# Kernel optimization log

Hardware: AMD Instinct MI355X
Metric: run time of the kernel (lower is better)

The kernel has to match this reference:

```python
"""Hybrid autoregressive decoder trunk, DEPTH layers.

Each layer has two sandwich-normalised sub-layers.
(1) Parallel-branch token mixing. h = RMSNorm(x) goes through ONE combined input projection whose columns are split among:
  A) HGRN2 gated linear recurrence (8 heads, key/state expansion 128, value 128), chunkwise form, with a per-layer lower-bounded forget gate and an output gate;
  B) multi-scale causal pooling (4 channel groups, trailing mean windows 2/4/8/16 minus the token), followed by a per-group linear map and a per-channel scale;
  C) differential attention (8 heads, two softmax maps per head with ALiBi and a learned lambda, sub-layer RMSNorm);
  plus three D_MODEL-wide sigmoid gate vectors.
  Each branch is projected to D_MODEL, the branches are merged as sum_k sigmoid(gate_k) * branch_k, and then one output projection is applied.
(2) SwiGLU FFN.
Each sub-layer is x <- x + RMSNorm_post(sublayer(RMSNorm_pre(x))).
Input x: (BATCH, SEQ, D_MODEL) float32. Output: (BATCH, SEQ, D_MODEL).
"""
import math
import jax
import jax.numpy as jnp
from jax import lax

D_MODEL = 4096
BATCH = 4
SEQ = 2048
DEPTH = 2

HG_HEADS = 8
HG_DK = 128
HG_DV = 128
HG_WIDTH = HG_HEADS * HG_DV
HG_CHUNK = 64
POOL_WINDOWS = (2, 4, 8, 16)
POOL_GROUPS = 4
POOL_GROUP_DIM = 256
POOL_WIDTH = POOL_GROUPS * POOL_GROUP_DIM
DA_HEADS = 8
DA_HEAD_DIM = 64
DA_VDIM = 2 * DA_HEAD_DIM
DA_WIDTH = DA_HEADS * DA_VDIM
Q_BLOCK = 128
N_BRANCH = 3
FFN_HIDDEN = -(-8 * D_MODEL // (3 * 256)) * 256
NORM_EPS = 1e-6

IN_SPLITS = (
    HG_HEADS * HG_DK,
    HG_HEADS * HG_DK,
    HG_WIDTH,
    HG_WIDTH,
    POOL_WIDTH,
    DA_HEADS * 2 * DA_HEAD_DIM,
    DA_HEADS * 2 * DA_HEAD_DIM,
    DA_WIDTH,
    N_BRANCH * D_MODEL,
)
IN_COLS = sum(IN_SPLITS)


def rms_norm(x, gain):
    xf = x.astype(jnp.float32)
    y = xf * lax.rsqrt(jnp.mean(xf * xf, axis=-1, keepdims=True) + NORM_EPS)
    return (y * gain.astype(jnp.float32)).astype(x.dtype)


def split_columns(proj):
    pieces, start = [], 0
    for size in IN_SPLITS:
        pieces.append(proj[..., start:start + size])
        start += size
    return pieces


def alibi_slopes(n_heads):
    return 2.0 ** (-8.0 * jnp.arange(1, n_heads + 1, dtype=jnp.float32) / n_heads)


def hgrn2_mixer(q, f_raw, v, g, lb, out_gain):
    """q, f_raw: (B,S,HG_HEADS*HG_DK); v, g: (B,S,HG_WIDTH); lb: (HG_HEADS*HG_DK,).
    S_t = diag(f_t) S_{t-1} + (1 - f_t) outer v_t ; o_t = S_t^T q_t, chunkwise."""
    B, S, _ = q.shape
    nc = S // HG_CHUNK
    f = lb.astype(jnp.float32) + (1.0 - lb.astype(jnp.float32)) * jax.nn.sigmoid(f_raw.astype(jnp.float32))
    log_f = jnp.log(f)
    k = 1.0 - f

    def to_chunks(t, d):
        return t.astype(jnp.float32).reshape(B, nc, HG_CHUNK, HG_HEADS, d).transpose(1, 0, 3, 2, 4)

    qc = to_chunks(q, HG_DK) * (HG_DK ** -0.5)
    kc = to_chunks(k, HG_DK)
    gc = to_chunks(log_f, HG_DK)
    vc = to_chunks(v, HG_DV)
    causal = jnp.tril(jnp.ones((HG_CHUNK, HG_CHUNK), dtype=bool))

    def chunk_step(state, inp):
        qb, kb, vb, gb = inp
        b = jnp.cumsum(gb, axis=2)
        o_inter = jnp.einsum('bhtk,bhkv->bhtv', qb * jnp.exp(b), state)
        diff = b[:, :, :, None, :] - b[:, :, None, :, :]
        decay = jnp.exp(jnp.where(causal[:, :, None], diff, -jnp.inf))
        scores = jnp.sum(qb[:, :, :, None, :] * kb[:, :, None, :, :] * decay, axis=-1)
        o_intra = jnp.einsum('bhts,bhsv->bhtv', scores, vb)
        b_last = b[:, :, -1:, :]
        new_state = jnp.exp(b_last[:, :, 0, :])[..., None] * state + jnp.einsum(
            'bhsk,bhsv->bhkv', kb * jnp.exp(b_last - b), vb)
        return new_state, o_inter + o_intra

    state0 = jnp.zeros((B, HG_HEADS, HG_DK, HG_DV), jnp.float32)
    _, o = lax.scan(chunk_step, state0, (qc, kc, vc, gc))
    o = o.transpose(1, 0, 3, 2, 4).reshape(B, S, HG_HEADS, HG_DV)
    o = o * lax.rsqrt(jnp.mean(o * o, axis=-1, keepdims=True) + NORM_EPS)
    o = o.reshape(B, S, HG_WIDTH) * out_gain.astype(jnp.float32)
    return (o * jax.nn.silu(g.astype(jnp.float32))).astype(q.dtype)


def pool_mixer(u, w_groups, scale):
    """u: (B,S,POOL_WIDTH). Per group: causal trailing mean over window w minus token."""
    B, S, _ = u.shape
    uf = u.astype(jnp.float32).reshape(B, S, POOL_GROUPS, POOL_GROUP_DIM)
    cs = jnp.concatenate([jnp.zeros((B, 1, POOL_GROUPS, POOL_GROUP_DIM), jnp.float32),
                          jnp.cumsum(uf, axis=1)], axis=1)
    t = jnp.arange(S)
    outs = []
    for j, w in enumerate(POOL_WINDOWS):
        start = jnp.maximum(t + 1 - w, 0)
        win_sum = cs[:, t + 1, j] - cs[:, start, j]
        count = (t + 1 - start).astype(jnp.float32)[None, :, None]
        outs.append(win_sum / count - uf[:, :, j])
    pooled = jnp.stack(outs, axis=2)
    mixed = jnp.einsum('bsgc,gcd->bsgd', pooled, w_groups.astype(jnp.float32))
    return (mixed.reshape(B, S, POOL_WIDTH) * scale.astype(jnp.float32)).astype(u.dtype)


def diff_attention(q, k, v, lam_params, subln_gain, lambda_init):
    """q, k: (B,S,DA_HEADS*2*DA_HEAD_DIM); v: (B,S,DA_WIDTH). Causal differential
    attention with ALiBi on both maps, swept over 128-query blocks."""
    B, S, _ = q.shape
    nb = S // Q_BLOCK
    qf = q.astype(jnp.float32).reshape(B, S, DA_HEADS, 2, DA_HEAD_DIM) * (DA_HEAD_DIM ** -0.5)
    kf = k.astype(jnp.float32).reshape(B, S, DA_HEADS, 2, DA_HEAD_DIM)
    vf = v.astype(jnp.float32).reshape(B, S, DA_HEADS, DA_VDIM)
    lp = lam_params.astype(jnp.float32)
    lam = jnp.exp(jnp.sum(lp[0] * lp[1])) - jnp.exp(jnp.sum(lp[2] * lp[3])) + lambda_init
    slopes = alibi_slopes(DA_HEADS)
    key_pos = jnp.arange(S)
    q_blocks = qf.reshape(B, nb, Q_BLOCK, DA_HEADS, 2, DA_HEAD_DIM).transpose(1, 0, 2, 3, 4, 5)

    def one_block(args):
        q_blk, blk = args
        q_pos = blk * Q_BLOCK + jnp.arange(Q_BLOCK)
        dist = (q_pos[:, None] - key_pos[None, :]).astype(jnp.float32)
        bias = -slopes[:, None, None] * dist
        s = jnp.einsum('bqhmd,bkhmd->bhmqk', q_blk, kf) + bias[None, :, None]
        s = jnp.where(dist >= 0, s, -jnp.inf)
        p = jax.nn.softmax(s, axis=-1)
        a = p[:, :, 0] - lam * p[:, :, 1]
        return jnp.einsum('bhqk,bkhv->bqhv', a, vf)

    o = lax.map(one_block, (q_blocks, jnp.arange(nb)))
    o = o.transpose(1, 0, 2, 3, 4).reshape(B, S, DA_HEADS, DA_VDIM)
    o = o * lax.rsqrt(jnp.mean(o * o, axis=-1, keepdims=True) + NORM_EPS) * subln_gain.astype(jnp.float32)
    o = o * (1.0 - lambda_init)
    return o.reshape(B, S, DA_WIDTH).astype(q.dtype)


def setup_inputs(seed: int = 0) -> dict:
    key = jax.random.key(seed)
    ks = jax.random.split(key, 20)
    L, D, F = DEPTH, D_MODEL, FFN_HIDDEN

    def nrm(k, shape, scale):
        return jax.random.normal(k, shape, jnp.float32) * scale

    def gain(k, shape):
        return 1.0 + 0.02 * jax.random.normal(k, shape, jnp.float32)

    return {
        "x": nrm(ks[0], (BATCH, SEQ, D), 1.0),
        "norm_mix_pre": gain(ks[1], (L, D)),
        "norm_mix_post": gain(ks[2], (L, D)),
        "norm_ffn_pre": gain(ks[3], (L, D)),
        "norm_ffn_post": gain(ks[4], (L, D)),
        "w_in": nrm(ks[5], (L, D, IN_COLS), D ** -0.5),
        "hgrn_lb_logits": nrm(ks[6], (L, HG_HEADS * HG_DK), 0.5),
        "hgrn_out_norm": gain(ks[7], (L, HG_WIDTH)),
        "pool_w": nrm(ks[8], (L, POOL_GROUPS, POOL_GROUP_DIM, POOL_GROUP_DIM), POOL_GROUP_DIM ** -0.5),
        "pool_scale": gain(ks[9], (L, POOL_WIDTH)),
        "diff_lambda": nrm(ks[10], (L, 4, DA_HEAD_DIM), 0.1),
        "diff_subln": gain(ks[11], (L, DA_VDIM)),
        "w_up_a": nrm(ks[12], (L, HG_WIDTH, D), HG_WIDTH ** -0.5),
        "w_up_b": nrm(ks[13], (L, POOL_WIDTH, D), POOL_WIDTH ** -0.5),
        "w_up_c": nrm(ks[14], (L, DA_WIDTH, D), DA_WIDTH ** -0.5),
        "w_out": nrm(ks[15], (L, D, D), D ** -0.5),
        "w_ffn_gate": nrm(ks[16], (L, D, F), D ** -0.5),
        "w_ffn_up": nrm(ks[17], (L, D, F), D ** -0.5),
        "w_ffn_down": nrm(ks[18], (L, F, D), F ** -0.5),
    }


def reference(x, norm_mix_pre, norm_mix_post, norm_ffn_pre, norm_ffn_post, w_in,
              hgrn_lb_logits, hgrn_out_norm, pool_w, pool_scale, diff_lambda, diff_subln,
              w_up_a, w_up_b, w_up_c, w_out, w_ffn_gate, w_ffn_up, w_ffn_down):
    B, S, D = x.shape
    lb_all = jnp.cumsum(jax.nn.softmax(hgrn_lb_logits.astype(jnp.float32), axis=0), axis=0)
    lb_all = lb_all - lb_all[0:1]
    for l in range(DEPTH):
        lambda_init = 0.8 - 0.6 * math.exp(-0.3 * l)
        h = rms_norm(x, norm_mix_pre[l])
        proj = h @ w_in[l]
        hq, hf, hv, hg, pu, dq, dk, dv, gate_logits = split_columns(proj)
        y_a = hgrn2_mixer(hq, hf, hv, hg, lb_all[l], hgrn_out_norm[l])
        y_b = pool_mixer(pu, pool_w[l], pool_scale[l])
        y_c = diff_attention(dq, dk, dv, diff_lambda[l], diff_subln[l], lambda_init)
        gates = jax.nn.sigmoid(gate_logits.astype(jnp.float32)).reshape(B, S, N_BRANCH, D)
        merged = (gates[:, :, 0] * (y_a @ w_up_a[l])
                  + gates[:, :, 1] * (y_b @ w_up_b[l])
                  + gates[:, :, 2] * (y_c @ w_up_c[l])).astype(x.dtype)
        x = x + rms_norm(merged @ w_out[l], norm_mix_post[l])
        h = rms_norm(x, norm_ffn_pre[l])
        ff = (jax.nn.silu(h @ w_ffn_gate[l]) * (h @ w_ffn_up[l])) @ w_ffn_down[l]
        x = x + rms_norm(ff, norm_ffn_post[l])
    return x
```

## Files before the change

kernel.hip:

```cpp
#include <hip/hip_runtime.h>
#include <hip/hip_bf16.h>
#include <cstdio>
#include <cstdint>
#include <cmath>

namespace pg8 {
#define PG8_LAS __attribute__((address_space(3)))
typedef unsigned short bf16_t;
typedef short bf16x8 __attribute__((ext_vector_type(8)));
typedef float f32x4 __attribute__((ext_vector_type(4)));
typedef float f32x2 __attribute__((ext_vector_type(2)));
typedef unsigned u32x4 __attribute__((ext_vector_type(4)));
typedef unsigned u32x2 __attribute__((ext_vector_type(2)));
constexpr int BM = 256, BK = 64, HALF = 128, HTB = HALF * BK * 2  , STAGE_BYTES = 8 * HTB, NXCD = 8, WGM = 8;

__host__ __device__ __forceinline__ int lds_byte(int r, int c) { const int st = (r >> 4) * 2 + (c >> 5), rr = r & 15, cc = c & 31, ob = rr * 64 + cc * 2; return st * 1024 + (ob ^ (((ob >> 9) & 1) << 5)); }
__host__ __device__ __forceinline__ void stage_rc(int b, int& R, int& C) { const int st = b / 1024, sb = b % 1024, swz = sb ^ (((sb >> 9) & 1) << 5); R = (st >> 1) * 16 + swz / 64; C = (st & 1) * 32 + (swz % 64) / 2; }
__host__ __device__ __forceinline__ int perm32(int rho) { const int n = rho >> 4, i = rho & 15; return 8 * (i >> 2) + 4 * n + (i & 3); }

struct Unit { int pm, pn, kind; const char* a; const char* b; };

struct TileOrder {
    int nM, nN, nwg, G, c;
    __device__ __forceinline__ void init(int nM_, int nN_, int G_, int c_) { nM = nM_; nN = nN_; nwg = nM * nN; G = G_; c = c_; }
// ... 613 lines not shown
        for (int i = 1; i < cnt; ++i) { float x[8]; unpack8(*(const GAS v4u*)(p - (size_t)i * NCOL), x);
#pragma unroll
            for (int j = 0; j < 8; ++j) sum[j] += x[j]; }
        const float inv = 1.0f / (float)cnt; float o[8];
#pragma unroll
        for (int j = 0; j < 8; ++j) o[j] = sum[j] * inv - cur[j];
        *(GAS v4u*)(WSP(bf16, WS_POOLED) + (size_t)row * 1024 + c8) = pack8(o);
    }
}
__device__ __forceinline__ void attn_combine_phase(Frame& F, const float* lp, const float* sub, float lambda_init) {
    const float lam = expf(wave_sum(lp[F.lane] * lp[64 + F.lane])) - expf(wave_sum(lp[128 + F.lane] * lp[192 + F.lane])) + lambda_init;
    bf16* yc = WSP(bf16, WS_Y) + (size_t)2 * M * 1024;
    const int gt = F.vcu * NTHR + F.tid, NGT = F.G * NTHR;
    for (int it = gt; it < M * 8 * 16; it += NGT) {
        const int l16 = it & 15, rh = it >> 4, h = rh & 7, row = rh >> 3, j = l16 >> 3, wcol = (l16 & 7) * 8;
        const bf16* o1 = WSP(bf16, WS_ATTO) + (size_t)row * 2048 + (h * 4 + j) * 64 + wcol;
        float a[8], b[8], d[8]; unpack8(*(const GAS v4u*)o1, a); unpack8(*(const GAS v4u*)(o1 + 128), b);
        float ss = 0.f;
#pragma unroll
        for (int k = 0; k < 8; ++k) { d[k] = a[k] - lam * b[k]; ss += d[k] * d[k]; }
        ss += xor_lane<1>(ss); ss += xor_lane<2>(ss); ss += xor_lane<4>(ss); ss += xor_lane<8>(ss);
        const float rstd = (1.0f / sqrtf(ss * (1.f / 128.f) + EPS)) * (1.0f - lambda_init);
#pragma unroll
        for (int k = 0; k < 8; ++k) d[k] = d[k] * rstd * sub[l16 * 8 + k];
        *(GAS v4u*)(yc + (size_t)row * 1024 + h * 128 + l16 * 8) = pack8(d);
    }
}

__device__ __forceinline__ void hg_gate(float z, float lb, float& logf_, float& k_) {
    z = fminf(fmaxf(z, -30.f), 30.f);
    const float e = expf(-z), sg = 1.0f / (1.0f + e), om = e * sg;
    logf_ = logf(lb + (1.0f - lb) * sg); k_ = (1.0f - lb) * om;
}
__device__ __forceinline__ void h1_unit(Frame& F, int layer, int u) {
    const int bh = u >> 5, c = u & 31, b = bh >> 3, h = bh & 7; const size_t r0 = (size_t)b * SEQ + c * 64;
    LAS float* gl = (LAS float*)(F.lds + RING_OFF); LAS float* kk = gl + 64 * 128; LAS float* vv = kk + 64 * 128;
    const float* lbp = WSP(float, WS_LB) + layer * 1024 + h * 128;
#pragma unroll
    for (int i = 0; i < 2; ++i) { const int vec = F.tid + NTHR * i, s = vec >> 4, k8 = (vec & 15) * 8;
        const bf16* pr = WSP(bf16, WS_PROJ) + (r0 + s) * NCOL + h * 128 + k8; float zf[8], zv[8];
        unpack8(*(const GAS v4u*)(pr + C_HF), zf); unpack8(*(const GAS v4u*)(pr + C_HV), zv);
#pragma unroll
        for (int j = 0; j < 8; ++j) { float lf, kq; hg_gate(zf[j], lbp[k8 + j], lf, kq); gl[s * 128 + k8 + j] = lf; kk[s * 128 + k8 + j] = kq; vv[s * 128 + k8 + j] = zv[j]; } }
    __syncthreads();
    if (F.tid < 128) { float a = 0.f; for (int s = 0; s < 64; ++s) { a += gl[s * 128 + F.tid]; gl[s * 128 + F.tid] = a; } }
    __syncthreads();
#pragma unroll
    for (int i = 0; i < 16; ++i) { const int idx = F.tid + NTHR * i, k = idx & 127; kk[idx] *= expf(gl[63 * 128 + k] - gl[idx]); }
    __syncthreads();
    { const int k = F.tid >> 2, vq = (F.tid & 3) * 32; f32x4 acc[8];
#pragma unroll
      for (int j = 0; j < 8; ++j) acc[j] = (f32x4){0.f, 0.f, 0.f, 0.f};
      for (int s = 0; s < 64; ++s) { const float a = kk[s * 128 + k]; const LAS f32x4* vp = (const LAS f32x4*)(vv + s * 128 + vq);
#pragma unroll
          for (int j = 0; j < 8; ++j) acc[j] += a * vp[j]; }
      GAS f32x4* lo = (GAS f32x4*)(WSP(float, WS_HGL) + ((size_t)u * 128 + k) * 128 + vq);
#pragma unroll
      for (int j = 0; j < 8; ++j) lo[j] = acc[j];
      if (F.tid < 128) WSP(float, WS_HGD)[(size_t)u * 128 + F.tid] = expf(gl[63 * 128 + F.tid]); }
    __syncthreads();
}
__device__ __forceinline__ void h2_phase(Frame& F) {
    const int gt = F.vcu * NTHR + F.tid, NGT = F.G * NTHR;
    for (int it = gt; it < 32 * 4096; it += NGT) {
        const int bh = it >> 12, e4 = it & 4095, k = e4 >> 5;
        f32x4 st = (f32x4){0.f, 0.f, 0.f, 0.f};
        for (int c = 0; c < 32; ++c) { const size_t u = (size_t)bh * 32 + c;
            *((GAS f32x4*)(WSP(float, WS_HGS) + u * 16384) + e4) = st;
            const float d = WSP(float, WS_HGD)[u * 128 + k]; const f32x4 lv = *((const GAS f32x4*)(WSP(float, WS_HGL) + u * 16384) + e4);
            st = d * st + lv; }
    }
}
__device__ __forceinline__ void h3_unit(Frame& F, int layer, int u, const float* hgnorm) {
    const int bh = u >> 5, c = u & 31, b = bh >> 3, h = bh & 7; const size_t r0 = (size_t)b * SEQ + c * 64;
    LAS float* qf = (LAS float*)(F.lds + RING_OFF); LAS float* kf = qf + 64 * 129; LAS float* bm = kf + 64 * 129; LAS float* Pm = bm + 64 * 129; LAS float* vv = kf;
    const float* lbp = WSP(float, WS_LB) + layer * 1024 + h * 128;
#pragma unroll
    for (int i = 0; i < 2; ++i) { const int vec = F.tid + NTHR * i, s = vec >> 4, k8 = (vec & 15) * 8;
        const bf16* pr = WSP(bf16, WS_PROJ) + (r0 + s) * NCOL + h * 128 + k8; float zf[8], zq[8];
        unpack8(*(const GAS v4u*)(pr + C_HF), zf); unpack8(*(const GAS v4u*)(pr + C_HQ), zq);
#pragma unroll
        for (int j = 0; j < 8; ++j) { float lf, kq; hg_gate(zf[j], lbp[k8 + j], lf, kq); bm[s * 129 + k8 + j] = lf; kf[s * 129 + k8 + j] = kq; qf[s * 129 + k8 + j] = zq[j]; } }
    __syncthreads();
    if (F.tid < 128) { float a = 0.f; for (int s = 0; s < 64; ++s) { a += bm[s * 129 + F.tid]; bm[s * 129 + F.tid] = a; } }
    __syncthreads();
    for (int i = 0; i < 8; ++i) { const int t = F.wave + 8 * i, s = F.lane; float p = 0.f;
        if (s <= t) { for (int k = 0; k < 128; ++k) p += qf[t * 129 + k] * kf[s * 129 + k] * expf(bm[t * 129 + k] - bm[s * 129 + k]); }
        Pm[t * 65 + s] = p; }
    __syncthreads();
#pragma unroll
    for (int i = 0; i < 16; ++i) { const int idx = F.tid + NTHR * i, s = idx >> 7, k = idx & 127; qf[s * 129 + k] *= expf(bm[s * 129 + k]); }
#pragma unroll
    for (int i = 0; i < 2; ++i) { const int vec = F.tid + NTHR * i, s = vec >> 4, k8 = (vec & 15) * 8; float zv[8];
        unpack8(*(const GAS v4u*)(WSP(bf16, WS_PROJ) + (r0 + s) * NCOL + C_HV + h * 128 + k8), zv);
#pragma unroll
        for (int j = 0; j < 8; ++j) vv[s * 128 + k8 + j] = zv[j]; }
    __syncthreads();
    { const int t = F.tid >> 3, vr = (F.tid & 7) * 16; f32x4 acc[4];
#pragma unroll
      for (int j = 0; j < 4; ++j) acc[j] = (f32x4){0.f, 0.f, 0.f, 0.f};
      const GAS f32x4* Sp = (const GAS f32x4*)(WSP(float, WS_HGS) + (size_t)u * 16384 + vr);
      for (int k = 0; k < 128; ++k) { const float a = qf[t * 129 + k];
#pragma unroll
          for (int j = 0; j < 4; ++j) acc[j] += a * Sp[k * 32 + j]; }
      for (int s = 0; s < 64; ++s) { const float p = Pm[t * 65 + s]; const LAS f32x4* vp = (const LAS f32x4*)(vv + s * 128 + vr);
#pragma unroll
          for (int j = 0; j < 4; ++j) acc[j] += p * vp[j]; }
      float ss = 0.f;
#pragma unroll
      for (int j = 0; j < 4; ++j) ss += (acc[j].x * acc[j].x + acc[j].y * acc[j].y) + (acc[j].z * acc[j].z + acc[j].w * acc[j].w);
      ss += xor_lane<1>(ss); ss += xor_lane<2>(ss); ss += xor_lane<4>(ss);
      const float rstd = 1.0f / sqrtf(ss * (1.f / 128.f) + EPS);
      const bf16* gp = WSP(bf16, WS_PROJ) + (r0 + t) * NCOL + C_HG + h * 128 + vr; const float* gn = hgnorm + h * 128 + vr;
      bf16* yo = WSP(bf16, WS_Y) + (r0 + t) * 1024 + h * 128 + vr;
#pragma unroll
      for (int half = 0; half < 2; ++half) { float g[8], o[8]; unpack8(*(const GAS v4u*)(gp + 8 * half), g);
#pragma unroll
          for (int j = 0; j < 8; ++j) { const float a = acc[2 * half + (j >> 2)][j & 3]; o[j] = a * rstd * gn[8 * half + j] * (g[j] * sigmoidf_(g[j])); }
          *(GAS v4u*)(yo + 8 * half) = pack8(o); } }
    __syncthreads();
}

struct SchedPlain {
    pg8::TileOrder T; const char* A; const char* B; size_t ta, tb;
    __device__ __forceinline__ bool next(int i, pg8::Unit& u) const { int pm, pn; if (!T.tile(i, pm, pn)) return false; u.pm = pm; u.pn = pn; u.kind = 0; u.a = A + (size_t)pm * ta; u.b = B + (size_t)pn * tb; return true; }
};
struct SchedUp {
    pg8::TileOrder T; const char* Y; const char* W;
    __device__ __forceinline__ bool next(int i, pg8::Unit& u) const { const int ti = i / 3, br = i - 3 * ti; int pm, pn; if (!T.tile(ti, pm, pn)) return false; u.pm = pm; u.pn = pn; u.kind = br;
        u.a = Y + ((size_t)br * M * 1024 + (size_t)pm * 256 * 1024) * 2; u.b = W + ((size_t)br * DM + (size_t)pn * 256) * 1024 * 2; return true; }
};
struct SchedPool {
    int G, c; const char* A; const char* B;
    __device__ __forceinline__ bool next(int i, pg8::Unit& u) const { const int L = i * G + c; if (L >= 128) return false; u.pm = L >> 2; u.pn = L & 3; u.kind = 0;
        u.a = A + ((size_t)u.pm * 256 * 1024 + (size_t)u.pn * 256) * 2; u.b = B + (size_t)u.pn * 65536 * 2; return true; }
};
struct EpiProj {
    static constexpr bool PERM = true; bf16* O;
    __device__ __forceinline__ bool keep(const pg8::Unit&) const { return false; }
    __device__ __forceinline__ void operator()(pg8::f32x4 (&acc)[2][2][4][2], const pg8::Unit& u, int wr, int wc, int fr, int fq) const {
        const float sc = (u.pn < 4) ? QSCALE_HG : ((u.pn >= 20 && u.pn < 24) ? attn_body::C2 : 1.0f);
        const int row0 = u.pm * 256 + wr * 64 + fr, col0 = u.pn * 256 + wc * 32 + 8 * fq;
#pragma unroll
        for (int ai = 0; ai < 2; ++ai)
#pragma unroll
            for (int m = 0; m < 4; ++m) { bf16* rowp = O + (size_t)(row0 + ai * 128 + m * 16) * NCOL + col0;
#pragma unroll
                for (int bj = 0; bj < 2; ++bj) { const pg8::f32x4 v0 = acc[ai][bj][m][0] * sc, v1 = acc[ai][bj][m][1] * sc;
                    pg8::u32x4 w; w.x = pg8::cvt_pk_bf16(v0[0], v0[1]); w.y = pg8::cvt_pk_bf16(v0[2], v0[3]); w.z = pg8::cvt_pk_bf16(v1[0], v1[1]); w.w = pg8::cvt_pk_bf16(v1[2], v1[3]);
                    *(pg8::u32x4*)(rowp + bj * 128) = w; } }
    }
};
// ... 50 lines not shown
    __device__ __forceinline__ bool keep(const pg8::Unit&) const { return false; }
    __device__ __forceinline__ void operator()(pg8::f32x4 (&acc)[2][2][4][2], const pg8::Unit& u, int wr, int wc, int fr, int fq) const {
        const int row0 = u.pm * 256 + wr * 64 + fr, col0 = u.pn * 256 + wc * 32 + 4 * fq;
#pragma unroll
        for (int ai = 0; ai < 2; ++ai)
#pragma unroll
            for (int m = 0; m < 4; ++m) { float* rowp = C + (size_t)(row0 + ai * 128 + m * 16) * DM + col0;
#pragma unroll
                for (int bj = 0; bj < 2; ++bj)
#pragma unroll
                    for (int n = 0; n < 2; ++n) *(pg8::f32x4*)(rowp + bj * 128 + n * 16) = acc[ai][bj][m][n]; }
    }
};
struct EpiSwiglu {
    static constexpr bool PERM = true; bf16* O;
    __device__ __forceinline__ bool keep(const pg8::Unit&) const { return false; }
    __device__ __forceinline__ void operator()(pg8::f32x4 (&acc)[2][2][4][2], const pg8::Unit& u, int wr, int wc, int fr, int fq) const {
        const int row0 = u.pm * 256 + wr * 64 + fr, col0 = u.pn * 128 + wc * 32 + 8 * fq;
#pragma unroll
        for (int ai = 0; ai < 2; ++ai)
#pragma unroll
            for (int m = 0; m < 4; ++m) { bf16* rowp = O + (size_t)(row0 + ai * 128 + m * 16) * FFN + col0; float o[8];
#pragma unroll
                for (int j = 0; j < 8; ++j) { const float g = acc[ai][0][m][j >> 2][j & 3], up = acc[ai][1][m][j >> 2][j & 3]; o[j] = g * pg8::fast_rcp(1.0f + __expf(-g)) * up; }
                pg8::u32x4 w; w.x = pg8::cvt_pk_bf16(o[0], o[1]); w.y = pg8::cvt_pk_bf16(o[2], o[3]); w.z = pg8::cvt_pk_bf16(o[4], o[5]); w.w = pg8::cvt_pk_bf16(o[6], o[7]);
                *(pg8::u32x4*)rowp = w; }
    }
};

#ifndef PH_ENABLE
#define PH_ENABLE 0xffff
#endif
#define PHE(b) ((PH_ENABLE >> (b)) & 1)
#define IN(k) (lo <= (k) && (k) < hi)
#define PHASE_ENTER() do { int t_ = threadIdx.x, b_ = blockIdx.x, g_ = gridDim.x; unsigned char* w_ = args.ws; asm volatile("" : "+v"(t_), "+s"(w_), "+s"(b_), "+s"(g_)); F.tid = t_; F.lane = t_ & 63; F.wave = __builtin_amdgcn_readfirstlane(t_ >> 6); F.ws = w_; \
        bid = b_; F.G = g_; F.vcu = (g_ % 8 == 0) ? (b_ % 8) * (g_ / 8) + b_ / 8 : b_; } while (0)
#define INP(i) ({ int i_ = (i); asm volatile("" : "+s"(i_)); args.in[i_]; })
#define SEAM(k) do { if (N_LAUNCHES == 1 && IN(k) && IN((k) + 1)) { XcdBarrier b_ = bar; unsigned* p_ = bar.bar; asm volatile("" : "+s"(p_)); b_.bar = p_; xcd_barrier(b_); } } while (0)
template <int l> __device__ __forceinline__ void layer_program(Frame& F, const Args& args, const XcdBarrier& bar, const int lo, const int hi, unsigned char* lds) {
    int bid = (int)blockIdx.x;
        const int pb = 1 + PH_PER_LAYER * l;
        const float lambda_init = (l == 0) ? 0.2f : 0.35550906759f;
        if (IN(pb + 0)) { PHASE_ENTER();
            SchedPlain S; S.T.init(M / 256, NCOL / 256, F.G, bid); S.A = (const char*)WSP(bf16, WS_H); S.B = (const char*)(WSP(bf16, WS_WIN) + (size_t)l * NCOL * DM); S.ta = (size_t)256 * DM * 2; S.tb = (size_t)256 * DM * 2;
            EpiProj E{WSP(bf16, WS_PROJ)};
            if constexpr (PHE(1)) pg8::gemm_phase<EpiProj, SchedPlain, true, true>(F.lds + RING_OFF, DM, DM, DM, S, E);
            SEAM(pb + 0);
        }
        if (IN(pb + 1)) { PHASE_ENTER();
            const attn_body::AttnTensors AT{(const attn_body::bf16*)(WSP(bf16, WS_PROJ) + C_DQ), (const attn_body::bf16*)(WSP(bf16, WS_PROJ) + C_DK), (const attn_body::bf16*)(WSP(bf16, WS_PROJ) + C_DV), (attn_body::bf16*)WSP(bf16, WS_ATTO)};
            const attn_body::StaticOrder S((int)F.G, bid);
            if constexpr (PHE(2)) attn_body::attn_phase<attn_body::StaticOrder>((char*)lds + RING_OFF, AT, S);
            __syncthreads();
            if constexpr (PHE(3)) { for (int u = F.vcu; u < 1024; u += F.G) h1_unit(F, l, u);
            pooled_phase(F); }
            SEAM(pb + 1);
        }
        if (IN(pb + 2)) { PHASE_ENTER();
            if constexpr (PHE(4)) { h2_phase(F);
            attn_combine_phase(F, INP(I_LAMBDA) + l * 256, INP(I_SUBLN) + l * 128, lambda_init); }
            SchedPool S; S.G = F.G; S.c = bid; S.A = (const char*)WSP(bf16, WS_POOLED); S.B = (const char*)(WSP(bf16, WS_POOLW) + (size_t)l * 4 * 65536);
            EpiPool E{WSP(bf16, WS_Y) + (size_t)M * 1024, INP(I_POOLSC) + l * 1024};
            if constexpr (PHE(4)) pg8::gemm_phase<EpiPool, SchedPool, true, true>(F.lds + RING_OFF, 256, 1024, 256, S, E);
            SEAM(pb + 2);
        }
        if (IN(pb + 3)) { PHASE_ENTER();
            if constexpr (PHE(5)) for (int u = F.vcu; u < 1024; u += F.G) h3_unit(F, l, u, INP(I_HGNORM) + l * 1024);
            SEAM(pb + 3);
        }
        if (IN(pb + 4)) { PHASE_ENTER();
            SchedUp S; S.T.init(M / 256, DM / 256, F.G, bid); S.Y = (const char*)WSP(bf16, WS_Y); S.W = (const char*)(WSP(bf16, WS_WUP) + (size_t)l * 3 * DM * 1024);
            EpiUp E{WSP(bf16, WS_PROJ) + C_GATE, WSP(bf16, WS_MERGED)};
            if constexpr (PHE(6)) pg8::gemm_phase<EpiUp, SchedUp, true, true>(F.lds + RING_OFF, 1024, 1024, 1024, S, E);
            SEAM(pb + 4);
        }
        if (IN(pb + 5)) { PHASE_ENTER();
            SchedPlain S; S.T.init(M / 256, DM / 256, F.G, bid); S.A = (const char*)WSP(bf16, WS_MERGED); S.B = (const char*)(WSP(bf16, WS_WOUT) + (size_t)l * DM * DM); S.ta = (size_t)256 * DM * 2; S.tb = (size_t)256 * DM * 2;
            EpiZ E{WSP(float, WS_Z)};
            if constexpr (PHE(7)) pg8::gemm_phase<EpiZ, SchedPlain, true, true>(F.lds + RING_OFF, DM, DM, DM, S, E);
            SEAM(pb + 5);
        }
        if (IN(pb + 6)) { PHASE_ENTER();
            if constexpr (PHE(8)) resnorm_phase(F, l == 0 ? INP(I_X) : (const float*)args.out, INP(I_NMPOST) + l * DM, INP(I_NFPRE) + l * DM);
            SEAM(pb + 6);
        }
        if (IN(pb + 7)) { PHASE_ENTER();
            SchedPlain S; S.T.init(M / 256, NGU / 256, F.G, bid); S.A = (const char*)WSP(bf16, WS_H); S.B = (const char*)(WSP(bf16, WS_WGU) + (size_t)l * NGU * DM); S.ta = (size_t)256 * DM * 2; S.tb = (size_t)256 * DM * 2;
            EpiSwiglu E{WSP(bf16, WS_PROJ)};
            if constexpr (PHE(9)) pg8::gemm_phase<EpiSwiglu, SchedPlain, true, true>(F.lds + RING_OFF, DM, DM, DM, S, E);
            SEAM(pb + 7);
        }
        if (IN(pb + 8)) { PHASE_ENTER();
            SchedPlain S; S.T.init(M / 256, DM / 256, F.G, bid); S.A = (const char*)WSP(bf16, WS_PROJ); S.B = (const char*)(WSP(bf16, WS_WDN) + (size_t)l * DM * FFN); S.ta = (size_t)256 * FFN * 2; S.tb = (size_t)256 * FFN * 2;
            EpiZ E{WSP(float, WS_Z)};
            if constexpr (PHE(10)) pg8::gemm_phase<EpiZ, SchedPlain, true, true>(F.lds + RING_OFF, FFN, FFN, FFN, S, E);
            SEAM(pb + 8);
        }
        if (IN(pb + 9)) { PHASE_ENTER();
            if constexpr (PHE(8)) resnorm_phase(F, (const float*)args.out, INP(I_NFPOST) + l * DM, (l + 1 < DEPTH) ? INP(I_NMPRE) + (l + 1) * DM : nullptr);
            SEAM(pb + 9);
        }
    }
__global__ void __launch_bounds__(NTHR, 2) trunk_fwd(Args args) {
    extern __shared__ __attribute__((aligned(16))) unsigned char lds[];
    Frame F;
    F.lds = (LAS unsigned char*)lds;
    F.MISC = (volatile LAS unsigned*)(F.lds + MISC_OFF);
    F.tid = threadIdx.x; F.lane = F.tid & 63; F.wave = __builtin_amdgcn_readfirstlane(F.tid >> 6);
    F.G = gridDim.x; { const int bx = blockIdx.x; F.vcu = (F.G % 8 == 0) ? (bx % 8) * (F.G / 8) + bx / 8 : bx; }
    F.ws = args.ws; F.out = args.out;
    gu32* const ctl = (gu32*)(args.ws + WS_CTL);
    for (int u = F.tid; u < (LDS_BYTES - LDSCTL_OFF) / 4; u += NTHR) ((LAS unsigned*)(F.lds + LDSCTL_OFF))[u] = 0u;
    __syncthreads();
    XcdBarrier bar; bar.bar = (unsigned*)(ctl + CW_BAR); bar.x = 0; bar.st = nullptr;
    if (N_LAUNCHES == 1) bar = xcd_barrier_post((unsigned*)(ctl + CW_BAR), F.MISC + 8);
    const int lo = args.ph_lo, hi = args.ph_hi;
    int bid = (int)blockIdx.x;

    if (IN(0)) { PHASE_ENTER(); if constexpr (PHE(0)) p0_prologue(F, args); SEAM(0); }

    layer_program<0>(F, args, bar, lo, hi, lds);
    layer_program<1>(F, args, bar, lo, hi, lds);
#undef IN
#undef SEAM
#undef PHASE_ENTER
#undef INP
}

extern "C" void kernel_launch(void* const* d_in, const int* in_sizes, int n_in, void* d_out, int out_size, void* d_ws, size_t ws_size, hipStream_t stream) {
    static int grid = 0;
    if (grid == 0) {
        if (n_in != 19 || in_sizes[0] != M * DM || out_size != M * DM || ws_size < WS_END) { fprintf(stderr, "kernel_launch: built for 19 inputs, x and out of %d floats, >= %zu bytes of workspace; got n_in %d, in0 %d, out %d, ws %zu; nothing launched\n", M * DM, (size_t)WS_END, n_in, n_in > 0 ? in_sizes[0] : -1, out_size, ws_size); grid = -1; return; }
        int dev = 0, cus = 0, per_cu = 0;
        if (hipGetDevice(&dev) != hipSuccess || hipDeviceGetAttribute(&cus, hipDeviceAttributeMultiprocessorCount, dev) != hipSuccess) { fprintf(stderr, "kernel_launch: hipGetDevice / hipDeviceGetAttribute failed; nothing launched\n"); grid = -1; return; }
        if (hipFuncSetAttribute((const void*)trunk_fwd, hipFuncAttributeMaxDynamicSharedMemorySize, LDS_BYTES) != hipSuccess) { fprintf(stderr, "kernel_launch: hipFuncSetAttribute failed; nothing launched\n"); grid = -1; return; }
        if (hipOccupancyMaxActiveBlocksPerMultiprocessor(&per_cu, (const void*)trunk_fwd, NTHR, LDS_BYTES) != hipSuccess || per_cu < 1)
            fprintf(stderr, "kernel_launch: note: the occupancy query reports %d workgroups per CU\n", per_cu);
        (void)hipGetLastError();
        grid = cus;
        if (grid != 256) fprintf(stderr, "kernel_launch: %d CUs; the attention unit order is built for 256\n", grid);
    }
    if (grid < 0) return;
    if (hipMemsetAsync((char*)d_ws + WS_CTL, 0, CTL_ZERO_BYTES, stream) != hipSuccess) { fprintf(stderr, "kernel_launch: hipMemsetAsync of the control words failed; nothing launched\n"); return; }
    Args a{};
    for (int i = 0; i < 19; ++i) a.in[i] = (const float*)d_in[i];
    a.out = (float*)d_out; a.ws = (unsigned char*)d_ws;
    for (int li = 0; li < N_LAUNCHES; ++li) {
        a.ph_lo = (N_LAUNCHES == 1) ? 0 : li; a.ph_hi = (N_LAUNCHES == 1) ? NPHASES : li + 1;
        hipLaunchKernelGGL(trunk_fwd, dim3(grid), dim3(NTHR), LDS_BYTES, stream, a);
        const hipError_t le = hipPeekAtLastError();
        if (le != hipSuccess) { fprintf(stderr, "kernel_launch: launch %d failed: %s\n", li, hipGetErrorName(le)); break; }
    }
// ... 2 lines not shown
```

Before: 9.029 ms.

## Move HGRN2 chunk kernels onto bf16 MFMA and store chunk states in bf16

Rewrites the HGRN2 chunk-local state build (h1) and the intra-chunk output (h3) to use 16x16x32 bf16 MFMA instructions in place of scalar fp32 LDS loops. Gate cumulative sums are now computed in registers per 16-row slice, and the causal score matrix uses block-triangular tiles. The per-chunk local states and propagated states (HGL/HGS) drop from fp32 to bf16, halving scan traffic. A PH_REPEAT profiling macro is also added, but it is off by default. The costs are reduced precision in the recurrence states and in the decay-scaled q/k factors.

```diff
diff --git a/kernel.hip b/kernel.hip
--- a/kernel.hip
+++ b/kernel.hip
@@ -669,92 +669,124 @@
     const float e = expf(-z), sg = 1.0f / (1.0f + e), om = e * sg;
     logf_ = logf(lb + (1.0f - lb) * sg); k_ = (1.0f - lb) * om;
 }
+typedef short hbf16x8 __attribute__((ext_vector_type(8)));
+__device__ __forceinline__ unsigned short ldg_u16(const bf16* p) { return *(const GAS unsigned short*)p; }
+constexpr int HP = 72, QP = 136;
 __device__ __forceinline__ void h1_unit(Frame& F, int layer, int u) {
     const int bh = u >> 5, c = u & 31, b = bh >> 3, h = bh & 7; const size_t r0 = (size_t)b * SEQ + c * 64;
-    LAS float* gl = (LAS float*)(F.lds + RING_OFF); LAS float* kk = gl + 64 * 128; LAS float* vv = kk + 64 * 128;
-    const float* lbp = WSP(float, WS_LB) + layer * 1024 + h * 128;
-#pragma unroll
-    for (int i = 0; i < 2; ++i) { const int vec = F.tid + NTHR * i, s = vec >> 4, k8 = (vec & 15) * 8;
-        const bf16* pr = WSP(bf16, WS_PROJ) + (r0 + s) * NCOL + h * 128 + k8; float zf[8], zv[8];
-        unpack8(*(const GAS v4u*)(pr + C_HF), zf); unpack8(*(const GAS v4u*)(pr + C_HV), zv);
-#pragma unroll
-        for (int j = 0; j < 8; ++j) { float lf, kq; hg_gate(zf[j], lbp[k8 + j], lf, kq); gl[s * 128 + k8 + j] = lf; kk[s * 128 + k8 + j] = kq; vv[s * 128 + k8 + j] = zv[j]; } }
+    LAS bf16* KDT = (LAS bf16*)(F.lds + RING_OFF); LAS bf16* VT = KDT + 128 * HP; LAS float* TOT = (LAS float*)(F.lds + RING_OFF + 2 * 128 * HP * 2);
+    const int ch = F.tid & 127, sc = F.tid >> 7, g = F.lane >> 4, c16 = F.lane & 15;
+    const bf16* pf = WSP(bf16, WS_PROJ) + (r0 + 16 * sc) * NCOL + C_HF + h * 128 + ch; const bf16* pv = pf + (C_HV - C_HF);
+    const float lb = WSP(float, WS_LB)[layer * 1024 + h * 128 + ch];
+    float bl[16], kq[16]; float run = 0.f;
+#pragma unroll
+    for (int i = 0; i < 16; ++i) { float lf; hg_gate(__uint_as_float((unsigned)ldg_u16(pf + (size_t)i * NCOL) << 16), lb, lf, kq[i]); run += lf; bl[i] = run; }
+    TOT[sc * 128 + ch] = run;
+    { v4u w0, w1; unsigned w[8];
+#pragma unroll
+      for (int i = 0; i < 8; ++i) w[i] = (unsigned)ldg_u16(pv + (size_t)(2 * i) * NCOL) | ((unsigned)ldg_u16(pv + (size_t)(2 * i + 1) * NCOL) << 16);
+      w0.x = w[0]; w0.y = w[1]; w0.z = w[2]; w0.w = w[3]; w1.x = w[4]; w1.y = w[5]; w1.z = w[6]; w1.w = w[7];
+      *(LAS v4u*)(VT + ch * HP + 16 * sc) = w0; *(LAS v4u*)(VT + ch * HP + 16 * sc + 8) = w1; }
     __syncthreads();
-    if (F.tid < 128) { float a = 0.f; for (int s = 0; s < 64; ++s) { a += gl[s * 128 + F.tid]; gl[s * 128 + F.tid] = a; } }
+    { const float t0 = TOT[ch], t1 = TOT[128 + ch], t2 = TOT[256 + ch], t3 = TOT[384 + ch];
+      const float r1 = t0, r2 = t0 + t1, r3 = r2 + t2, tot = r3 + t3, off = (sc == 0) ? 0.f : ((sc == 1) ? r1 : ((sc == 2) ? r2 : r3));
+      float kd[16];
+#pragma unroll
+      for (int i = 0; i < 16; ++i) kd[i] = kq[i] * expf(tot - (off + bl[i]));
+      v4u w0, w1; w0.x = pk2(kd[0], kd[1]); w0.y = pk2(kd[2], kd[3]); w0.z = pk2(kd[4], kd[5]); w0.w = pk2(kd[6], kd[7]); w1.x = pk2(kd[8], kd[9]); w1.y = pk2(kd[10], kd[11]); w1.z = pk2(kd[12], kd[13]); w1.w = pk2(kd[14], kd[15]);
+      *(LAS v4u*)(KDT + ch * HP + 16 * sc) = w0; *(LAS v4u*)(KDT + ch * HP + 16 * sc + 8) = w1;
+      if (sc == 0) WSP(float, WS_HGD)[(size_t)u * 128 + ch] = expf(tot); }
     __syncthreads();
-#pragma unroll
-    for (int i = 0; i < 16; ++i) { const int idx = F.tid + NTHR * i, k = idx & 127; kk[idx] *= expf(gl[63 * 128 + k] - gl[idx]); }
-    __syncthreads();
-    { const int k = F.tid >> 2, vq = (F.tid & 3) * 32; f32x4 acc[8];
-#pragma unroll
-      for (int j = 0; j < 8; ++j) acc[j] = (f32x4){0.f, 0.f, 0.f, 0.f};
-      for (int s = 0; s < 64; ++s) { const float a = kk[s * 128 + k]; const LAS f32x4* vp = (const LAS f32x4*)(vv + s * 128 + vq);
-#pragma unroll
-          for (int j = 0; j < 8; ++j) acc[j] += a * vp[j]; }
-      GAS f32x4* lo = (GAS f32x4*)(WSP(float, WS_HGL) + ((size_t)u * 128 + k) * 128 + vq);
-#pragma unroll
-      for (int j = 0; j < 8; ++j) lo[j] = acc[j];
-      if (F.tid < 128) WSP(float, WS_HGD)[(size_t)u * 128 + F.tid] = expf(gl[63 * 128 + F.tid]); }
+    { const int w = F.wave;
+      const hbf16x8 a0 = *(const LAS hbf16x8*)(KDT + (16 * w + c16) * HP + 8 * g), a1 = *(const LAS hbf16x8*)(KDT + (16 * w + c16) * HP + 32 + 8 * g);
+      bf16* lt = WSP(bf16, WS_HGL) + (size_t)u * 16384 + 16 * w + 4 * g;
+#pragma unroll
+      for (int n = 0; n < 8; ++n) {
+          const hbf16x8 b0 = *(const LAS hbf16x8*)(VT + (16 * n + c16) * HP + 8 * g), b1 = *(const LAS hbf16x8*)(VT + (16 * n + c16) * HP + 32 + 8 * g);
+          f32x4 acc = (f32x4){0.f, 0.f, 0.f, 0.f};
+          acc = __builtin_amdgcn_mfma_f32_16x16x32_bf16(a0, b0, acc, 0, 0, 0); acc = __builtin_amdgcn_mfma_f32_16x16x32_bf16(a1, b1, acc, 0, 0, 0);
+          v2u o; o.x = pk2(acc[0], acc[1]); o.y = pk2(acc[2], acc[3]);
+          *(GAS v2u*)(lt + (size_t)(16 * n + c16) * 128) = o; } }
     __syncthreads();
 }
 __device__ __forceinline__ void h2_phase(Frame& F) {
     const int gt = F.vcu * NTHR + F.tid, NGT = F.G * NTHR;
     for (int it = gt; it < 32 * 4096; it += NGT) {
-        const int bh = it >> 12, e4 = it & 4095, k = e4 >> 5;
+        const int bh = it >> 12, e4 = it & 4095, k4 = e4 & 31;
         f32x4 st = (f32x4){0.f, 0.f, 0.f, 0.f};
         for (int c = 0; c < 32; ++c) { const size_t u = (size_t)bh * 32 + c;
-            *((GAS f32x4*)(WSP(float, WS_HGS) + u * 16384) + e4) = st;
-            const float d = WSP(float, WS_HGD)[u * 128 + k]; const f32x4 lv = *((const GAS f32x4*)(WSP(float, WS_HGL) + u * 16384) + e4);
-            st = d * st + lv; }
+            v2u so; so.x = pk2(st[0], st[1]); so.y = pk2(st[2], st[3]);
+            *((GAS v2u*)(WSP(bf16, WS_HGS) + u * 16384) + e4) = so;
+            const f32x4 d = *((const GAS f32x4*)(WSP(float, WS_HGD) + u * 128) + k4); const v2u lw = *((const GAS v2u*)(WSP(bf16, WS_HGL) + u * 16384) + e4);
+            st[0] = d[0] * st[0] + bflo(lw.x); st[1] = d[1] * st[1] + bfhi(lw.x); st[2] = d[2] * st[2] + bflo(lw.y); st[3] = d[3] * st[3] + bfhi(lw.y); }
     }
 }
 __device__ __forceinline__ void h3_unit(Frame& F, int layer, int u, const float* hgnorm) {
     const int bh = u >> 5, c = u & 31, b = bh >> 3, h = bh & 7; const size_t r0 = (size_t)b * SEQ + c * 64;
-    LAS float* qf = (LAS float*)(F.lds + RING_OFF); LAS float* kf = qf + 64 * 129; LAS float* bm = kf + 64 * 129; LAS float* Pm = bm + 64 * 129; LAS float* vv = kf;
-    const float* lbp = WSP(float, WS_LB) + layer * 1024 + h * 128;
-#pragma unroll
-    for (int i = 0; i < 2; ++i) { const int vec = F.tid + NTHR * i, s = vec >> 4, k8 = (vec & 15) * 8;
-        const bf16* pr = WSP(bf16, WS_PROJ) + (r0 + s) * NCOL + h * 128 + k8; float zf[8], zq[8];
-        unpack8(*(const GAS v4u*)(pr + C_HF), zf); unpack8(*(const GAS v4u*)(pr + C_HQ), zq);
-#pragma unroll
-        for (int j = 0; j < 8; ++j) { float lf, kq; hg_gate(zf[j], lbp[k8 + j], lf, kq); bm[s * 129 + k8 + j] = lf; kf[s * 129 + k8 + j] = kq; qf[s * 129 + k8 + j] = zq[j]; } }
+    LAS bf16* QE = (LAS bf16*)(F.lds + RING_OFF); LAS bf16* QI = QE + 64 * QP; LAS bf16* KT = QI + 64 * QP; LAS bf16* VT = KT + 160 * QP; LAS bf16* PM = VT + 128 * HP;
+    LAS float* TOT = (LAS float*)(PM + 64 * HP); LAS float* SS = TOT + 512;
+    static_assert((2 * 64 * QP + 160 * QP + 128 * HP + 64 * HP) * 2 + 512 * 4 + 128 * 4 <= RING_BYTES, "H3 LDS");
+    const int ch = F.tid & 127, sc = F.tid >> 7, g = F.lane >> 4, c16 = F.lane & 15;
+    const bf16* pf = WSP(bf16, WS_PROJ) + (r0 + 16 * sc) * NCOL + C_HF + h * 128 + ch; const bf16* pq = pf + (C_HQ - C_HF); const bf16* pv = pf + (C_HV - C_HF);
+    const float lb = WSP(float, WS_LB)[layer * 1024 + h * 128 + ch];
+    float bl[16], kq[16], q[16]; float run = 0.f;
+#pragma unroll
+    for (int i = 0; i < 16; ++i) { float lf; hg_gate(__uint_as_float((unsigned)ldg_u16(pf + (size_t)i * NCOL) << 16), lb, lf, kq[i]); run += lf; bl[i] = run; q[i] = __uint_as_float((unsigned)ldg_u16(pq + (size_t)i * NCOL) << 16); }
+    TOT[sc * 128 + ch] = run;
+    { v4u w0, w1; unsigned w[8];
+#pragma unroll
+      for (int i = 0; i < 8; ++i) w[i] = (unsigned)ldg_u16(pv + (size_t)(2 * i) * NCOL) | ((unsigned)ldg_u16(pv + (size_t)(2 * i + 1) * NCOL) << 16);
+      w0.x = w[0]; w0.y = w[1]; w0.z = w[2]; w0.w = w[3]; w1.x = w[4]; w1.y = w[5]; w1.z = w[6]; w1.w = w[7];
+      *(LAS v4u*)(VT + ch * HP + 16 * sc) = w0; *(LAS v4u*)(VT + ch * HP + 16 * sc + 8) = w1; }
+    for (int i = F.tid; i < 64 * HP * 2 / 16; i += NTHR) ((LAS v4u*)PM)[i] = (v4u){0u, 0u, 0u, 0u};
     __syncthreads();
-    if (F.tid < 128) { float a = 0.f; for (int s = 0; s < 64; ++s) { a += bm[s * 129 + F.tid]; bm[s * 129 + F.tid] = a; } }
+    { const float t0 = TOT[ch], t1 = TOT[128 + ch], t2 = TOT[256 + ch];
+      float rr[4]; rr[0] = 0.f; rr[1] = t0; rr[2] = t0 + t1; rr[3] = rr[2] + t2;
+      const float off = (sc == 0) ? rr[0] : ((sc == 1) ? rr[1] : ((sc == 2) ? rr[2] : rr[3]));
+#pragma unroll
+      for (int i = 0; i < 16; ++i) { const int t = 16 * sc + i; const float bt = off + bl[i];
+          QE[t * QP + ch] = (bf16)f2bf(q[i] * expf(bt)); QI[t * QP + ch] = (bf16)f2bf(q[i] * expf(bl[i]));
+#pragma unroll
+          for (int ii = 0; ii < 4; ++ii) if (ii >= sc) KT[(8 * ii * (ii + 1) + t) * QP + ch] = (bf16)f2bf(kq[i] * expf(rr[ii] - bt)); } }
     __syncthreads();
-    for (int i = 0; i < 8; ++i) { const int t = F.wave + 8 * i, s = F.lane; float p = 0.f;
-        if (s <= t) { for (int k = 0; k < 128; ++k) p += qf[t * 129 + k] * kf[s * 129 + k] * expf(bm[t * 129 + k] - bm[s * 129 + k]); }
-        Pm[t * 65 + s] = p; }
+#pragma unroll
+    for (int rep = 0; rep < 2; ++rep) { const int blk = F.wave + 8 * rep;
+        if (blk < 10) { const int i = (blk >= 6) ? 3 : ((blk >= 3) ? 2 : ((blk >= 1) ? 1 : 0)), j = blk - (i * (i + 1)) / 2;
+            f32x4 acc = (f32x4){0.f, 0.f, 0.f, 0.f};
+#pragma unroll
+            for (int ks = 0; ks < 4; ++ks) { const hbf16x8 a = *(const LAS hbf16x8*)(QI + (16 * i + c16) * QP + 32 * ks + 8 * g), bb = *(const LAS hbf16x8*)(KT + (8 * i * (i + 1) + 16 * j + c16) * QP + 32 * ks + 8 * g);
+                acc = __builtin_amdgcn_mfma_f32_16x16x32_bf16(a, bb, acc, 0, 0, 0); }
+#pragma unroll
+            for (int r = 0; r < 4; ++r) { const int tl = 4 * g + r; const float val = (i == j && c16 > tl) ? 0.f : acc[r]; PM[(16 * i + tl) * HP + 16 * j + c16] = (bf16)f2bf(val); } } }
     __syncthreads();
-#pragma unroll
-    for (int i = 0; i < 16; ++i) { const int idx = F.tid + NTHR * i, s = idx >> 7, k = idx & 127; qf[s * 129 + k] *= expf(bm[s * 129 + k]); }
-#pragma unroll
-    for (int i = 0; i < 2; ++i) { const int vec = F.tid + NTHR * i, s = vec >> 4, k8 = (vec & 15) * 8; float zv[8];
-        unpack8(*(const GAS v4u*)(WSP(bf16, WS_PROJ) + (r0 + s) * NCOL + C_HV + h * 128 + k8), zv);
-#pragma unroll
-        for (int j = 0; j < 8; ++j) vv[s * 128 + k8 + j] = zv[j]; }
-    __syncthreads();
-    { const int t = F.tid >> 3, vr = (F.tid & 7) * 16; f32x4 acc[4];
-#pragma unroll
-      for (int j = 0; j < 4; ++j) acc[j] = (f32x4){0.f, 0.f, 0.f, 0.f};
-      const GAS f32x4* Sp = (const GAS f32x4*)(WSP(float, WS_HGS) + (size_t)u * 16384 + vr);
-      for (int k = 0; k < 128; ++k) { const float a = qf[t * 129 + k];
-#pragma unroll
-          for (int j = 0; j < 4; ++j) acc[j] += a * Sp[k * 32 + j]; }
-      for (int s = 0; s < 64; ++s) { const float p = Pm[t * 65 + s]; const LAS f32x4* vp = (const LAS f32x4*)(vv + s * 128 + vr);
-#pragma unroll
-          for (int j = 0; j < 4; ++j) acc[j] += p * vp[j]; }
-      float ss = 0.f;
-#pragma unroll
-      for (int j = 0; j < 4; ++j) ss += (acc[j].x * acc[j].x + acc[j].y * acc[j].y) + (acc[j].z * acc[j].z + acc[j].w * acc[j].w);
-      ss += xor_lane<1>(ss); ss += xor_lane<2>(ss); ss += xor_lane<4>(ss);
-      const float rstd = 1.0f / sqrtf(ss * (1.f / 128.f) + EPS);
-      const bf16* gp = WSP(bf16, WS_PROJ) + (r0 + t) * NCOL + C_HG + h * 128 + vr; const float* gn = hgnorm + h * 128 + vr;
-      bf16* yo = WSP(bf16, WS_Y) + (r0 + t) * 1024 + h * 128 + vr;
-#pragma unroll
-      for (int half = 0; half < 2; ++half) { float g[8], o[8]; unpack8(*(const GAS v4u*)(gp + 8 * half), g);
-#pragma unroll
-          for (int j = 0; j < 8; ++j) { const float a = acc[2 * half + (j >> 2)][j & 3]; o[j] = a * rstd * gn[8 * half + j] * (g[j] * sigmoidf_(g[j])); }
-          *(GAS v4u*)(yo + 8 * half) = pack8(o); } }
+    { const int tb = F.wave & 3, vh = F.wave >> 2; f32x4 acc[4];
+#pragma unroll
+      for (int n = 0; n < 4; ++n) acc[n] = (f32x4){0.f, 0.f, 0.f, 0.f};
+      const bf16* st = WSP(bf16, WS_HGS) + (size_t)u * 16384 + (size_t)(64 * vh + c16) * 128 + 8 * g;
+#pragma unroll
+      for (int ks = 0; ks < 4; ++ks) { const hbf16x8 a = *(const LAS hbf16x8*)(QE + (16 * tb + c16) * QP + 32 * ks + 8 * g);
+#pragma unroll
+          for (int n = 0; n < 4; ++n) { const hbf16x8 bb = *(const GAS hbf16x8*)(st + (size_t)(16 * n) * 128 + 32 * ks); acc[n] = __builtin_amdgcn_mfma_f32_16x16x32_bf16(a, bb, acc[n], 0, 0, 0); } }
+      const int nss = (tb >= 2) ? 2 : 1;
+      for (int ss = 0; ss < nss; ++ss) { const hbf16x8 a = *(const LAS hbf16x8*)(PM + (16 * tb + c16) * HP + 32 * ss + 8 * g);
+#pragma unroll
+          for (int n = 0; n < 4; ++n) { const hbf16x8 bb = *(const LAS hbf16x8*)(VT + (64 * vh + 16 * n + c16) * HP + 32 * ss + 8 * g); acc[n] = __builtin_amdgcn_mfma_f32_16x16x32_bf16(a, bb, acc[n], 0, 0, 0); } }
+      float part[4];
+#pragma unroll
+      for (int r = 0; r < 4; ++r) { float s = 0.f;
+#pragma unroll
+          for (int n = 0; n < 4; ++n) s += acc[n][r] * acc[n][r];
+          s += xor_lane<1>(s); s += xor_lane<2>(s); s += xor_lane<4>(s); s += xor_lane<8>(s); part[r] = s; }
+      if (c16 == 0) {
+#pragma unroll
+          for (int r = 0; r < 4; ++r) SS[vh * 64 + 16 * tb + 4 * g + r] = part[r]; }
+      __syncthreads();
+#pragma unroll
+      for (int r = 0; r < 4; ++r) { const int t = 16 * tb + 4 * g + r; const float rstd = 1.0f / sqrtf((SS[t] + SS[64 + t]) * (1.f / 128.f) + EPS);
+          const bf16* gp = WSP(bf16, WS_PROJ) + (r0 + t) * NCOL + C_HG + h * 128 + 64 * vh + c16; bf16* yo = WSP(bf16, WS_Y) + (r0 + t) * 1024 + h * 128 + 64 * vh + c16;
+#pragma unroll
+          for (int n = 0; n < 4; ++n) { const float gz = __uint_as_float((unsigned)ldg_u16(gp + 16 * n) << 16); const float y = acc[n][r] * rstd * hgnorm[h * 128 + 64 * vh + 16 * n + c16] * (gz * sigmoidf_(gz));
+              *(GAS unsigned short*)(yo + 16 * n) = (unsigned short)f2bf(y); } } }
     __syncthreads();
 }
 
@@ -871,6 +903,11 @@
 #define PH_ENABLE 0xffff
 #endif
 #define PHE(b) ((PH_ENABLE >> (b)) & 1)
+#ifndef PH_REPEAT
+#define PH_REPEAT 0x0
+#endif
+#define PHR(b) ((PH_REPEAT >> (b)) & 1)
+#define RUN(b, ...) do { if constexpr (PHE(b)) { __VA_ARGS__; } if constexpr (PHR(b)) { __syncthreads(); __VA_ARGS__; } } while (0)
 #define IN(k) (lo <= (k) && (k) < hi)
 #define PHASE_ENTER() do { int t_ = threadIdx.x, b_ = blockIdx.x, g_ = gridDim.x; unsigned char* w_ = args.ws; asm volatile("" : "+v"(t_), "+s"(w_), "+s"(b_), "+s"(g_)); F.tid = t_; F.lane = t_ & 63; F.wave = __builtin_amdgcn_readfirstlane(t_ >> 6); F.ws = w_; \
         bid = b_; F.G = g_; F.vcu = (g_ % 8 == 0) ? (b_ % 8) * (g_ / 8) + b_ / 8 : b_; } while (0)
@@ -883,60 +920,58 @@
         if (IN(pb + 0)) { PHASE_ENTER();
             SchedPlain S; S.T.init(M / 256, NCOL / 256, F.G, bid); S.A = (const char*)WSP(bf16, WS_H); S.B = (const char*)(WSP(bf16, WS_WIN) + (size_t)l * NCOL * DM); S.ta = (size_t)256 * DM * 2; S.tb = (size_t)256 * DM * 2;
             EpiProj E{WSP(bf16, WS_PROJ)};
-            if constexpr (PHE(1)) pg8::gemm_phase<EpiProj, SchedPlain, true, true>(F.lds + RING_OFF, DM, DM, DM, S, E);
+            RUN(1, pg8::gemm_phase<EpiProj, SchedPlain, true, true>(F.lds + RING_OFF, DM, DM, DM, S, E));
             SEAM(pb + 0);
         }
         if (IN(pb + 1)) { PHASE_ENTER();
             const attn_body::AttnTensors AT{(const attn_body::bf16*)(WSP(bf16, WS_PROJ) + C_DQ), (const attn_body::bf16*)(WSP(bf16, WS_PROJ) + C_DK), (const attn_body::bf16*)(WSP(bf16, WS_PROJ) + C_DV), (attn_body::bf16*)WSP(bf16, WS_ATTO)};
             const attn_body::StaticOrder S((int)F.G, bid);
-            if constexpr (PHE(2)) attn_body::attn_phase<attn_body::StaticOrder>((char*)lds + RING_OFF, AT, S);
+            RUN(2, attn_body::attn_phase<attn_body::StaticOrder>((char*)lds + RING_OFF, AT, S));
             __syncthreads();
-            if constexpr (PHE(3)) { for (int u = F.vcu; u < 1024; u += F.G) h1_unit(F, l, u);
-            pooled_phase(F); }
+            RUN(3, for (int u = F.vcu; u < 1024; u += F.G) h1_unit(F, l, u); pooled_phase(F));
             SEAM(pb + 1);
         }
         if (IN(pb + 2)) { PHASE_ENTER();
-            if constexpr (PHE(4)) { h2_phase(F);
-            attn_combine_phase(F, INP(I_LAMBDA) + l * 256, INP(I_SUBLN) + l * 128, lambda_init); }
+            RUN(4, h2_phase(F); attn_combine_phase(F, INP(I_LAMBDA) + l * 256, INP(I_SUBLN) + l * 128, lambda_init));
             SchedPool S; S.G = F.G; S.c = bid; S.A = (const char*)WSP(bf16, WS_POOLED); S.B = (const char*)(WSP(bf16, WS_POOLW) + (size_t)l * 4 * 65536);
             EpiPool E{WSP(bf16, WS_Y) + (size_t)M * 1024, INP(I_POOLSC) + l * 1024};
-            if constexpr (PHE(4)) pg8::gemm_phase<EpiPool, SchedPool, true, true>(F.lds + RING_OFF, 256, 1024, 256, S, E);
+            RUN(4, pg8::gemm_phase<EpiPool, SchedPool, true, true>(F.lds + RING_OFF, 256, 1024, 256, S, E));
             SEAM(pb + 2);
         }
         if (IN(pb + 3)) { PHASE_ENTER();
-            if constexpr (PHE(5)) for (int u = F.vcu; u < 1024; u += F.G) h3_unit(F, l, u, INP(I_HGNORM) + l * 1024);
+            RUN(5, for (int u = F.vcu; u < 1024; u += F.G) h3_unit(F, l, u, INP(I_HGNORM) + l * 1024));
             SEAM(pb + 3);
         }
         if (IN(pb + 4)) { PHASE_ENTER();
             SchedUp S; S.T.init(M / 256, DM / 256, F.G, bid); S.Y = (const char*)WSP(bf16, WS_Y); S.W = (const char*)(WSP(bf16, WS_WUP) + (size_t)l * 3 * DM * 1024);
             EpiUp E{WSP(bf16, WS_PROJ) + C_GATE, WSP(bf16, WS_MERGED)};
-            if constexpr (PHE(6)) pg8::gemm_phase<EpiUp, SchedUp, true, true>(F.lds + RING_OFF, 1024, 1024, 1024, S, E);
+            RUN(6, pg8::gemm_phase<EpiUp, SchedUp, true, true>(F.lds + RING_OFF, 1024, 1024, 1024, S, E));
             SEAM(pb + 4);
         }
         if (IN(pb + 5)) { PHASE_ENTER();
             SchedPlain S; S.T.init(M / 256, DM / 256, F.G, bid); S.A = (const char*)WSP(bf16, WS_MERGED); S.B = (const char*)(WSP(bf16, WS_WOUT) + (size_t)l * DM * DM); S.ta = (size_t)256 * DM * 2; S.tb = (size_t)256 * DM * 2;
             EpiZ E{WSP(float, WS_Z)};
-            if constexpr (PHE(7)) pg8::gemm_phase<EpiZ, SchedPlain, true, true>(F.lds + RING_OFF, DM, DM, DM, S, E);
+            RUN(7, pg8::gemm_phase<EpiZ, SchedPlain, true, true>(F.lds + RING_OFF, DM, DM, DM, S, E));
             SEAM(pb + 5);
         }
         if (IN(pb + 6)) { PHASE_ENTER();
-            if constexpr (PHE(8)) resnorm_phase(F, l == 0 ? INP(I_X) : (const float*)args.out, INP(I_NMPOST) + l * DM, INP(I_NFPRE) + l * DM);
+            RUN(8, resnorm_phase(F, l == 0 ? INP(I_X) : (const float*)args.out, INP(I_NMPOST) + l * DM, INP(I_NFPRE) + l * DM));
             SEAM(pb + 6);
         }
         if (IN(pb + 7)) { PHASE_ENTER();
             SchedPlain S; S.T.init(M / 256, NGU / 256, F.G, bid); S.A = (const char*)WSP(bf16, WS_H); S.B = (const char*)(WSP(bf16, WS_WGU) + (size_t)l * NGU * DM); S.ta = (size_t)256 * DM * 2; S.tb = (size_t)256 * DM * 2;
             EpiSwiglu E{WSP(bf16, WS_PROJ)};
-            if constexpr (PHE(9)) pg8::gemm_phase<EpiSwiglu, SchedPlain, true, true>(F.lds + RING_OFF, DM, DM, DM, S, E);
+            RUN(9, pg8::gemm_phase<EpiSwiglu, SchedPlain, true, true>(F.lds + RING_OFF, DM, DM, DM, S, E));
             SEAM(pb + 7);
         }
         if (IN(pb + 8)) { PHASE_ENTER();
             SchedPlain S; S.T.init(M / 256, DM / 256, F.G, bid); S.A = (const char*)WSP(bf16, WS_PROJ); S.B = (const char*)(WSP(bf16, WS_WDN) + (size_t)l * DM * FFN); S.ta = (size_t)256 * FFN * 2; S.tb = (size_t)256 * FFN * 2;
             EpiZ E{WSP(float, WS_Z)};
-            if constexpr (PHE(10)) pg8::gemm_phase<EpiZ, SchedPlain, true, true>(F.lds + RING_OFF, FFN, FFN, FFN, S, E);
+            RUN(10, pg8::gemm_phase<EpiZ, SchedPlain, true, true>(F.lds + RING_OFF, FFN, FFN, FFN, S, E));
             SEAM(pb + 8);
         }
         if (IN(pb + 9)) { PHASE_ENTER();
-            if constexpr (PHE(8)) resnorm_phase(F, (const float*)args.out, INP(I_NFPOST) + l * DM, (l + 1 < DEPTH) ? INP(I_NMPRE) + (l + 1) * DM : nullptr);
+            RUN(8, resnorm_phase(F, (const float*)args.out, INP(I_NFPOST) + l * DM, (l + 1 < DEPTH) ? INP(I_NMPRE) + (l + 1) * DM : nullptr));
             SEAM(pb + 9);
         }
     }
@@ -956,7 +991,7 @@
     const int lo = args.ph_lo, hi = args.ph_hi;
     int bid = (int)blockIdx.x;
 
-    if (IN(0)) { PHASE_ENTER(); if constexpr (PHE(0)) p0_prologue(F, args); SEAM(0); }
+    if (IN(0)) { PHASE_ENTER(); RUN(0, p0_prologue(F, args)); SEAM(0); }
 
     layer_program<0>(F, args, bar, lo, hi, lds);
     layer_program<1>(F, args, bar, lo, hi, lds);
```

After: 7.984 ms. -11.6%, faster.
